# Optimization experiments

Measured on AMD Instinct MI355X. Metric: run time of the kernel, lower is better.

The kernel has to match this reference:

```python
"""One inference step of a hybrid decoder trunk (DEPTH layers, parallel head groups, Hymba-style).

Each layer:
  h = RMSNorm(x); proj = h @ w_in, whose columns are split between two head groups:
    (A) multi-scale causal pooling mixer: 4 channel groups with trailing windows 2/4/8/16
        (cumulative-sum form, mean over available positions minus the token itself),
        then a per-group linear map and a learned per-channel scale;
    (B) RWKV-7 time mixer: 16 heads of 64, token shift, data-dependent decay,
        generalised delta-rule matrix state S <- S diag(w) + (S a) b^T + v k^T, y = S r,
        per-head GroupNorm, r*k bonus term, output gate.
  x = x + concat(A, B) @ w_out
  x = x + SwiGLU(RMSNorm(x))
Final RMSNorm.

Inputs:
  x_prompt    (BATCH, SEQ, D_MODEL)          new sequences at positions 0..SEQ-1
  x_sample    (DEC_BATCH, DEC_SEQ, D_MODEL)  new tokens at positions PAST_LEN..PAST_LEN+DEC_SEQ-1
  state_pool  (DEPTH, DEC_BATCH, POOL_HIST, POOL_WIDTH)             last 15 pooling-mixer input rows
  state_shift (DEPTH, DEC_BATCH, SHIFT_WIDTH)                       last projected RWKV row (token shift)
  state_wkv   (DEPTH, DEC_BATCH, N_HEADS, HEAD_DIM, HEAD_DIM)       RWKV-7 matrix state [value, key]
  followed by the layer weights.
Outputs (tuple):
  y_prompt          (BATCH, SEQ, D_MODEL)
  y_sample          (DEC_BATCH, DEC_SEQ, D_MODEL)
  new_pool_prompt   (DEPTH, BATCH, POOL_HIST, POOL_WIDTH)
  new_shift_prompt  (DEPTH, BATCH, SHIFT_WIDTH)
  new_wkv_prompt    (DEPTH, BATCH, N_HEADS, HEAD_DIM, HEAD_DIM)
  new_pool_sample   (DEPTH, DEC_BATCH, POOL_HIST, POOL_WIDTH)
  new_shift_sample  (DEPTH, DEC_BATCH, SHIFT_WIDTH)
  new_wkv_sample    (DEPTH, DEC_BATCH, N_HEADS, HEAD_DIM, HEAD_DIM)
"""
import jax
import jax.numpy as jnp
from jax import lax

D_MODEL = 2048
BATCH = 4
SEQ = 2048
DEPTH = 1
DEC_BATCH = 128
DEC_SEQ = 1
PAST_LEN = 16384

MIX_WIDTH = D_MODEL
POOL_WIDTH = MIX_WIDTH // 2
RWKV_WIDTH = MIX_WIDTH - POOL_WIDTH
POOL_WINDOWS = (2, 4, 8, 16)
N_POOL_GROUPS = len(POOL_WINDOWS)
POOL_GROUP = POOL_WIDTH // N_POOL_GROUPS
POOL_HIST = max(POOL_WINDOWS) - 1
HEAD_DIM = 64
N_HEADS = RWKV_WIDTH // HEAD_DIM
DECAY_RANK = 64
AAA_RANK = 64
GATE_RANK = 160
SHIFT_WIDTH = 3 * RWKV_WIDTH + DECAY_RANK + AAA_RANK + GATE_RANK
PROJ_WIDTH = POOL_WIDTH + SHIFT_WIDTH
D_FF = ((8 * D_MODEL + 3 * 256 - 1) // (3 * 256)) * 256
RMS_EPS = 1e-6
GN_EPS = 64e-5
NORM_EPS_SQ = 1e-24


def rmsnorm(x, g):
    x32 = x.astype(jnp.float32)
    y = x32 * lax.rsqrt(jnp.mean(x32 * x32, axis=-1, keepdims=True) + RMS_EPS)
    return (y * g.astype(jnp.float32)).astype(x.dtype)


def pool_mixer(u, prev, start, w_pool, pool_scale):
    B, T, _ = u.shape
    full = jnp.concatenate([prev.astype(u.dtype), u], axis=1)
    cs = jnp.pad(jnp.cumsum(full.astype(jnp.float32), axis=1), ((0, 0), (1, 0), (0, 0)))
    pos = (start + jnp.arange(T)).astype(jnp.float32)
    end = POOL_HIST + 1
    means = []
    for g, w in enumerate(POOL_WINDOWS):
        c = slice(g * POOL_GROUP, (g + 1) * POOL_GROUP)
        s = cs[:, end:end + T, c] - cs[:, end - w:end - w + T, c]
        cnt = jnp.minimum(pos + 1.0, float(w))
        means.append(s / cnt[None, :, None])
    pooled = jnp.concatenate(means, axis=-1) - u.astype(jnp.float32)
    pooled = pooled.reshape(B, T, N_POOL_GROUPS, POOL_GROUP)
    out = jnp.einsum('btgc,gcd->btgd', pooled, w_pool.astype(jnp.float32))
    out = out.reshape(B, T, POOL_WIDTH) * pool_scale.astype(jnp.float32)
    return out, full[:, -POOL_HIST:]


def wkv_scan(state0, r, decay, k, v, aa, bb):
    def step(S, inp):
        r_t, w_t, k_t, v_t, a_t, b_t = inp
        Sa = jnp.einsum('bhvk,bhk->bhv', S, a_t)
        S = S * w_t[:, :, None, :] + Sa[..., None] * b_t[:, :, None, :] + v_t[..., None] * k_t[:, :, None, :]
        y = jnp.einsum('bhvk,bhk->bhv', S, r_t)
        return S, y
    xs = (jnp.moveaxis(r, 1, 0), jnp.moveaxis(decay, 1, 0), jnp.moveaxis(k, 1, 0),
          jnp.moveaxis(v, 1, 0), jnp.moveaxis(aa, 1, 0), jnp.moveaxis(bb, 1, 0))
    S, ys = lax.scan(step, state0, xs)
    return jnp.moveaxis(ys, 0, 1), S


def rwkv7_mixer(p, shift_prev, wkv_prev, mu_shift, w0, w2, a0, a2, g2, k_k, k_a, r_k, gn_w, gn_b):
    B, T, _ = p.shape
    C = RWKV_WIDTH
    f32 = jnp.float32
    p32 = p.astype(f32)
    p_prev = jnp.concatenate([shift_prev.astype(f32)[:, None, :], p32[:, :-1]], axis=1)
    pm = p32 + (p_prev - p32) * mu_shift.astype(f32)
    r = pm[..., :C]
    k = pm[..., C:2 * C]
    v = pm[..., 2 * C:3 * C]
    o = 3 * C
    wd = pm[..., o:o + DECAY_RANK]
    o = o + DECAY_RANK
    ad = pm[..., o:o + AAA_RANK]
    o = o + AAA_RANK
    gd = pm[..., o:o + GATE_RANK]
    w = -jax.nn.softplus(-(w0.astype(f32) + jnp.tanh(wd) @ w2.astype(f32))) - 0.5
    decay = jnp.exp(-jnp.exp(w))
    a = jax.nn.sigmoid(a0.astype(f32) + ad @ a2.astype(f32))
    gate = jax.nn.sigmoid(gd) @ g2.astype(f32)
    kk = (k * k_k.astype(f32)).reshape(B, T, N_HEADS, HEAD_DIM)
    kk = kk * lax.rsqrt(jnp.maximum(jnp.sum(kk * kk, axis=-1, keepdims=True), NORM_EPS_SQ))
    k = k * (1.0 + (a - 1.0) * k_a.astype(f32))
    rh = r.reshape(B, T, N_HEADS, HEAD_DIM)
    kh = k.reshape(B, T, N_HEADS, HEAD_DIM)
    vh = v.reshape(B, T, N_HEADS, HEAD_DIM)
    ah = a.reshape(B, T, N_HEADS, HEAD_DIM)
    dh = decay.reshape(B, T, N_HEADS, HEAD_DIM)
    y, wkv_new = wkv_scan(wkv_prev.astype(f32), rh, dh, kh, vh, -kk, kk * ah)
    mu = jnp.mean(y, axis=-1, keepdims=True)
    var = jnp.mean(jnp.square(y - mu), axis=-1, keepdims=True)
    yn = ((y - mu) * lax.rsqrt(var + GN_EPS)).reshape(B, T, C) * gn_w.astype(f32) + gn_b.astype(f32)
    bonus = jnp.sum(rh * kh * r_k.astype(f32), axis=-1, keepdims=True) * vh
    out = (yn + bonus.reshape(B, T, C)) * gate
    return out, p[:, -1], wkv_new


def mixer_block(x, pool_prev, shift_prev, wkv_prev, start, norm_mix, w_in, w_pool, pool_scale,
                mu_shift, w0, w2, a0, a2, g2, k_k, k_a, r_k, gn_w, gn_b, w_out):
    h = rmsnorm(x, norm_mix)
    proj = jnp.einsum('btd,de->bte', h, w_in)
    pool_out, pool_new = pool_mixer(proj[..., :POOL_WIDTH], pool_prev, start, w_pool, pool_scale)
    rwkv_out, shift_new, wkv_new = rwkv7_mixer(proj[..., POOL_WIDTH:], shift_prev, wkv_prev, mu_shift,
                                               w0, w2, a0, a2, g2, k_k, k_a, r_k, gn_w, gn_b)
    mix = jnp.concatenate([pool_out, rwkv_out], axis=-1).astype(x.dtype)
    x = x + jnp.einsum('btc,cd->btd', mix, w_out)
    return x, pool_new, shift_new, wkv_new.astype(wkv_prev.dtype)


def swiglu_ffn(x, norm_ffn, w_gate, w_up, w_down):
    h = rmsnorm(x, norm_ffn)
    u = jax.nn.silu(h @ w_gate) * (h @ w_up)
    return x + u @ w_down


def setup_inputs(seed: int = 0) -> dict:
    key = jax.random.key(seed)
    ks = list(jax.random.split(key, 32))

    def nrm(i, shape, scale):
        return scale * jax.random.normal(ks[i], shape, jnp.float32)

    C = RWKV_WIDTH
    n = jnp.arange(C, dtype=jnp.float32) / (C - 1)
    w0_base = -6.0 + 5.0 * n ** 0.85 + 0.5
    return {
        "x_prompt": nrm(0, (BATCH, SEQ, D_MODEL), 1.0),
        "x_sample": nrm(1, (DEC_BATCH, DEC_SEQ, D_MODEL), 1.0),
        "state_pool": nrm(2, (DEPTH, DEC_BATCH, POOL_HIST, POOL_WIDTH), 1.0),
        "state_shift": nrm(3, (DEPTH, DEC_BATCH, SHIFT_WIDTH), 1.0),
        "state_wkv": nrm(4, (DEPTH, DEC_BATCH, N_HEADS, HEAD_DIM, HEAD_DIM), 0.5),
        "norm_mix": 1.0 + nrm(5, (DEPTH, D_MODEL), 0.02),
        "w_in": nrm(6, (DEPTH, D_MODEL, PROJ_WIDTH), D_MODEL ** -0.5),
        "w_pool": nrm(7, (DEPTH, N_POOL_GROUPS, POOL_GROUP, POOL_GROUP), POOL_GROUP ** -0.5),
        "pool_scale": 1.0 + nrm(8, (DEPTH, POOL_WIDTH), 0.1),
        "mu_shift": jax.random.uniform(ks[9], (DEPTH, SHIFT_WIDTH), jnp.float32),
        "w0": w0_base[None, :] + nrm(10, (DEPTH, C), 0.1),
        "w2": nrm(11, (DEPTH, DECAY_RANK, C), 0.5 * DECAY_RANK ** -0.5),
        "a0": nrm(12, (DEPTH, C), 0.1),
        "a2": nrm(13, (DEPTH, AAA_RANK, C), AAA_RANK ** -0.5),
        "g2": nrm(14, (DEPTH, GATE_RANK, C), GATE_RANK ** -0.5),
        "k_k": 0.85 + nrm(15, (DEPTH, C), 0.02),
        "k_a": 1.0 + nrm(16, (DEPTH, C), 0.02),
        "r_k": nrm(17, (DEPTH, N_HEADS, HEAD_DIM), 0.1),
        "gn_w": 1.0 + nrm(18, (DEPTH, C), 0.02),
        "gn_b": nrm(19, (DEPTH, C), 0.02),
        "w_out": nrm(20, (DEPTH, MIX_WIDTH, D_MODEL), MIX_WIDTH ** -0.5),
        "norm_ffn": 1.0 + nrm(21, (DEPTH, D_MODEL), 0.02),
        "w_gate": nrm(22, (DEPTH, D_MODEL, D_FF), D_MODEL ** -0.5),
        "w_up": nrm(23, (DEPTH, D_MODEL, D_FF), D_MODEL ** -0.5),
        "w_down": nrm(24, (DEPTH, D_FF, D_MODEL), D_FF ** -0.5),
        "norm_final": 1.0 + nrm(25, (D_MODEL,), 0.02),
    }


def reference(x_prompt, x_sample, state_pool, state_shift, state_wkv, norm_mix, w_in, w_pool,
              pool_scale, mu_shift, w0, w2, a0, a2, g2, k_k, k_a, r_k, gn_w, gn_b, w_out,
              norm_ffn, w_gate, w_up, w_down, norm_final):
    def run_group(x, pool_st, shift_st, wkv_st, start):
        pools, shifts, wkvs = [], [], []
        for l in range(DEPTH):
            x, p_new, s_new, w_new = mixer_block(
                x, pool_st[l], shift_st[l], wkv_st[l], start, norm_mix[l], w_in[l], w_pool[l],
                pool_scale[l], mu_shift[l], w0[l], w2[l], a0[l], a2[l], g2[l], k_k[l], k_a[l],
                r_k[l], gn_w[l], gn_b[l], w_out[l])
            x = swiglu_ffn(x, norm_ffn[l], w_gate[l], w_up[l], w_down[l])
            pools.append(p_new)
            shifts.append(s_new)
            wkvs.append(w_new)
        return rmsnorm(x, norm_final), jnp.stack(pools), jnp.stack(shifts), jnp.stack(wkvs)

    B = x_prompt.shape[0]
    pool0 = jnp.zeros((DEPTH, B, POOL_HIST, POOL_WIDTH), x_prompt.dtype)
    shift0 = jnp.zeros((DEPTH, B, SHIFT_WIDTH), x_prompt.dtype)
    wkv0 = jnp.zeros((DEPTH, B, N_HEADS, HEAD_DIM, HEAD_DIM), state_wkv.dtype)
    y_prompt, new_pool_prompt, new_shift_prompt, new_wkv_prompt = run_group(x_prompt, pool0, shift0, wkv0, 0)
    y_sample, new_pool_sample, new_shift_sample, new_wkv_sample = run_group(
        x_sample, state_pool, state_shift, state_wkv, PAST_LEN)
    return (y_prompt, y_sample, new_pool_prompt, new_shift_prompt, new_wkv_prompt,
            new_pool_sample, new_shift_sample, new_wkv_sample)
```

## Files before the change

kernel.hip:

```cpp
#include <hip/hip_runtime.h>
#include <hip/hip_cooperative_groups.h>
#include <cstdio>
namespace cg = cooperative_groups;

#define LAS __attribute__((address_space(3)))
typedef unsigned short bf16_t;
typedef short bf16x8 __attribute__((ext_vector_type(8)));
typedef float f32x4 __attribute__((ext_vector_type(4)));
typedef float f32x2 __attribute__((ext_vector_type(2)));
typedef unsigned u32x4 __attribute__((ext_vector_type(4)));
typedef unsigned u32x2 __attribute__((ext_vector_type(2)));

constexpr int D = 2048, TT = 2048, MPR = 8192, MSA = 128, MV = 8320, MPAD = 8448;
constexpr int PW = 1024, SW = 3360, PJ = 4384, PJP = 4608, DFF = 5632, CW = 1024, NH = 16;
constexpr int NTHR = 512, LDS_BYTES = 131072;
constexpr float RMS_EPS = 1e-6f, GN_EPS = 64e-5f;

constexpr size_t WS_WIN = 0;
constexpr size_t WS_WOUT = WS_WIN + (size_t)PJP * D * 2;
constexpr size_t WS_WGU = WS_WOUT + (size_t)D * D * 2;
constexpr size_t WS_WDN = WS_WGU + (size_t)2 * DFF * D * 2;
constexpr size_t WS_WPOOL = WS_WDN + (size_t)D * DFF * 2;
constexpr size_t WS_WLORA = WS_WPOOL + (size_t)4 * 256 * 256 * 2;
constexpr size_t WS_R1 = WS_WLORA + (size_t)3 * 1024 * 256 * 2;
constexpr size_t WS_PROJ = WS_R1 + (size_t)MPAD * D * 2;
constexpr size_t WS_A = WS_PROJ + (size_t)MPAD * PJP * 2;
constexpr size_t WS_GATE = WS_A + (size_t)MPAD * CW * 2;
constexpr size_t WS_MIX = WS_GATE + (size_t)MPAD * CW * 2;
constexpr size_t WS_ROWSQ = WS_MIX + (size_t)MPAD * D * 2;
constexpr size_t WS_BONUS = WS_ROWSQ + (size_t)2 * MPAD * 4;
constexpr size_t WS_BAR = WS_BONUS + (size_t)MV * NH * 4;
constexpr size_t WS_END = WS_BAR + 4096;
static_assert((size_t)MPAD * DFF * 2 <= (WS_MIX - WS_PROJ), "U must fit in proj+a+gate");
constexpr size_t R1_POOLED = 0, R1_L = (size_t)MPAD * PW * 2;
constexpr int KS6 = 8, KS8 = 11;
static_assert((size_t)KS6 * MSA * D * 4 <= (size_t)MPAD * CW * 2 && (size_t)KS8 * MSA * D * 4 <= (size_t)MPAD * D * 2, "partial buffers alias WS_A / WS_R1");

constexpr size_t OUT_Y = 0;
constexpr size_t OUT_POOLP = (size_t)MV * D;
constexpr size_t OUT_SHIFTP = OUT_POOLP + (size_t)4 * 15 * PW;
constexpr size_t OUT_WKVP = OUT_SHIFTP + (size_t)4 * SW;
constexpr size_t OUT_POOLS = OUT_WKVP + (size_t)4 * NH * 64 * 64;
constexpr size_t OUT_SHIFTS = OUT_POOLS + (size_t)MSA * 15 * PW;
constexpr size_t OUT_WKVS = OUT_SHIFTS + (size_t)MSA * SW;
constexpr size_t SCR_Y = 0;
constexpr size_t SCR_DEC = (size_t)MPR * CW;
static_assert(SCR_DEC + (size_t)MV * CW <= OUT_POOLP, "scratch must fit in the y region");

struct Params { const float* in[26]; float* out; unsigned char* ws; int multi; int phase; };

__device__ __forceinline__ float bf2f(unsigned b) { return __uint_as_float(b << 16); }
__device__ __forceinline__ unsigned f2bf(float f) { unsigned u = __float_as_uint(f); u += 0x7FFFu + ((u >> 16) & 1u); return u >> 16; }
__device__ __forceinline__ unsigned pk_bf16(float lo, float hi) { unsigned r; asm volatile("v_cvt_pk_bf16_f32 %0, %1, %2" : "=v"(r) : "v"(lo), "v"(hi)); return r; }
template <int CTRL> __device__ __forceinline__ float dpp(float x) { return __int_as_float(__builtin_amdgcn_update_dpp(0, __float_as_int(x), CTRL, 0xF, 0xF, true)); }
__device__ __forceinline__ float red16(float x) {
    x += dpp<0x128>(x); x += dpp<0x124>(x); x += dpp<0x4E>(x); x += dpp<0xB1>(x); return x;
}
__device__ __forceinline__ float wsum(float x) { x = red16(x); x += __shfl_xor(x, 16); x += __shfl_xor(x, 32); return x; }
__device__ __forceinline__ float fma_(float a, float b, float c) { float d; asm("v_fma_f32 %0, %1, %2, %3" : "=v"(d) : "v"(a), "v"(b), "v"(c)); return d; }
__device__ __forceinline__ f32x2 pkmul_(f32x2 a, f32x2 b) { f32x2 d; asm("v_pk_mul_f32 %0, %1, %2" : "=v"(d) : "v"(a), "v"(b)); return d; }
__device__ __forceinline__ f32x2 pkfma_(f32x2 a, f32x2 b, f32x2 c) { f32x2 d; asm("v_pk_fma_f32 %0, %1, %2, %3" : "=v"(d) : "v"(a), "v"(b), "v"(c)); return d; }
__device__ __forceinline__ f32x2 pkfma_b(f32x2 a, f32x2 s, f32x2 c) { f32x2 d; asm("v_pk_fma_f32 %0, %1, %2, %3 op_sel_hi:[1,0,1]" : "=v"(d) : "v"(a), "v"(s), "v"(c)); return d; }
__device__ __forceinline__ f32x2 lo2(f32x4 v) { return __builtin_shufflevector(v, v, 0, 1); }
__device__ __forceinline__ f32x2 hi2(f32x4 v) { return __builtin_shufflevector(v, v, 2, 3); }
__device__ __forceinline__ float mul_(float a, float b) { float d; asm("v_mul_f32 %0, %1, %2" : "=v"(d) : "v"(a), "v"(b)); return d; }
__device__ __forceinline__ float sigmoidf_(float x) { return 1.0f / (1.0f + __expf(-x)); }

#define WG_BAR() do { asm volatile("s_waitcnt lgkmcnt(0)" ::: "memory"); __builtin_amdgcn_s_barrier(); asm volatile("" ::: "memory"); } while (0)

__device__ __forceinline__ void grid_bar(unsigned* ctr, unsigned target) {
    asm volatile("s_waitcnt vmcnt(0) lgkmcnt(0)" ::: "memory");
    __syncthreads();
    if (threadIdx.x == 0) {
        __builtin_amdgcn_fence(__ATOMIC_RELEASE, "agent");
        asm volatile("s_waitcnt vmcnt(0)" ::: "memory");
        __hip_atomic_fetch_add(ctr, 1u, __ATOMIC_RELAXED, __HIP_MEMORY_SCOPE_AGENT);
        while (__hip_atomic_load(ctr, __ATOMIC_RELAXED, __HIP_MEMORY_SCOPE_AGENT) < target) __builtin_amdgcn_s_sleep(4);
        __builtin_amdgcn_fence(__ATOMIC_ACQUIRE, "agent");
        asm volatile("s_waitcnt vmcnt(0)" ::: "memory");
    }
    __syncthreads();
}

namespace pg8 {
constexpr int BM = 256, BK = 64, HALF = 128, HTB = HALF * BK * 2, NXCD = 8, WGM = 8;
__device__ __forceinline__ int lds_byte(int r, int c) { const int st = (r >> 4) * 2 + (c >> 5), rr = r & 15, cc = c & 31, ob = rr * 64 + cc * 2; return st * 1024 + (ob ^ (((ob >> 9) & 1) << 5)); }
__device__ __forceinline__ void stage_rc(int b, int& R, int& C) { const int st = b / 1024, sb = b % 1024, swz = sb ^ (((sb >> 9) & 1) << 5); R = (st >> 1) * 16 + swz / 64; C = (st & 1) * 32 + (swz % 64) / 2; }
__device__ __forceinline__ int perm32(int rho) { const int n = rho >> 4, i = rho & 15; return 8 * (i >> 2) + 4 * n + (i & 3); }
struct Unit { int pm, pn, ks, koff; };
struct Gemm { const bf16_t* A; const bf16_t* Bt; int lda, ldb, K; };
struct StaticOrder {
    int nM, nN, nwg, G, c;
    __device__ void init(int M, int N, int G_, int c_) { nM = M / BM; nN = N / BM; nwg = nM * nN; G = G_; c = c_; }
    __device__ bool next(int i, Unit& u) const {
        const long L = (long)i * G + c; if (L >= nwg) return false;
        int wgid = (int)L; { const int q = nwg / NXCD, r = nwg % NXCD, xcd = wgid % NXCD, off = wgid / NXCD; wgid = (xcd < r ? xcd * (q + 1) : r * (q + 1) + (xcd - r) * q) + off; }
        const int nig = WGM * nN, gid = wgid / nig, fm = gid * WGM, gsz = (nM - fm) < WGM ? (nM - fm) : WGM;
        u.pm = fm + ((wgid % nig) % gsz); u.pn = (wgid % nig) / gsz; u.ks = 0; u.koff = 0; return true;
    }
};
struct SplitKOrder {
    int nN, nks, pm, kchunk, G, c;
    __device__ bool next(int i, Unit& u) const { const long L = (long)i * G + c; if (L >= (long)nN * nks) return false;
        u.pm = pm; u.pn = (int)(L % nN); u.ks = (int)(L / nN); u.koff = u.ks * kchunk; return true; }
};

template <class Epi, class Sched>
__device__ __forceinline__ void gemm_phase(LAS unsigned char* lds, const Gemm g, const Sched& S, const Epi& E) {
    const int tid = threadIdx.x, wid = __builtin_amdgcn_readfirstlane(tid >> 6), lane = tid & 63, wr = wid >> 2, wc = wid & 3, fr = lane & 15, fq = lane >> 4;
    const int K = g.K, nt = K / BK;
    unsigned voffA[2], voffB[2];
#pragma unroll
    for (int i = 0; i < 2; ++i) { int R, C; stage_rc(tid * 16 + i * 8192, R, C); const int Rb = Epi::PERM ? ((R & ~31) + perm32(R & 31)) : R;
        voffA[i] = (unsigned)(R * g.lda + C) * 2u; voffB[i] = (unsigned)(Rb * g.ldb + C) * 2u; }
    const size_t kstep = (size_t)(BK * 2);
    const size_t hstepA = (size_t)HALF * g.lda * 2, hstepB = (size_t)HALF * g.ldb * 2;
    const size_t tstepA = 2 * hstepA, tstepB = 2 * hstepB;
    const unsigned ldsw = (unsigned)wid * 1024u;
    const int aoff = lds_byte(wr * 64 + fr, fq * 8), boff = lds_byte(wc * 32 + fr, fq * 8);
#define PG8_SA(b, h) (((b) * 2 + (h)) * HTB)
#define PG8_SB(b, h) ((4 + (b) * 2 + (h)) * HTB)
#define PG8_STAGE(bufoff, gbase, voff) do { _Pragma("unroll") for (int _i = 0; _i < 2; ++_i) \
        __builtin_amdgcn_global_load_lds((const unsigned*)((const char*)(gbase) + (voff)[_i]), (LAS unsigned*)(lds + (bufoff) + ldsw + _i * 8192), 16, 0, 0); } while (0)
#define PG8_LDA(dst, b, h) do { _Pragma("unroll") for (int m = 0; m < 4; ++m) _Pragma("unroll") for (int k = 0; k < 2; ++k) dst[m][k] = *(const LAS bf16x8*)(lds + PG8_SA(b, h) + aoff + m * 2048 + k * 1024); } while (0)
#define PG8_LDB(dst, b, h) do { _Pragma("unroll") for (int n = 0; n < 2; ++n) _Pragma("unroll") for (int k = 0; k < 2; ++k) dst[n][k] = *(const LAS bf16x8*)(lds + PG8_SB(b, h) + boff + n * 2048 + k * 1024); } while (0)
#define PG8_MMA(ai, bj, At, Bt) do { __builtin_amdgcn_s_setprio(1); _Pragma("unroll") for (int m = 0; m < 4; ++m) _Pragma("unroll") for (int n = 0; n < 2; ++n) _Pragma("unroll") for (int k = 0; k < 2; ++k) \
        acc[ai][bj][m][n] = __builtin_amdgcn_mfma_f32_16x16x32_bf16(Bt[n][k], At[m][k], acc[ai][bj][m][n], 0, 0, 0); __builtin_amdgcn_s_setprio(0); } while (0)
#define PG8_WAIT_V(n) asm volatile("s_waitcnt vmcnt(" #n ")" ::: "memory")
#define PG8_WAIT_L(n) asm volatile("s_waitcnt lgkmcnt(" #n ")" ::: "memory")
#define PG8_BAR __builtin_amdgcn_s_barrier()
#define PG8_SCHED __builtin_amdgcn_sched_barrier(0)
    Unit cur, nxt; int ui = 0;
    if (!S.next(0, cur)) return;
    f32x4 acc[2][2][4][2];
#pragma unroll
    for (int a = 0; a < 2; ++a)
#pragma unroll
        for (int b = 0; b < 2; ++b)
#pragma unroll
            for (int m = 0; m < 4; ++m)
#pragma unroll
                for (int n = 0; n < 2; ++n) acc[a][b][m][n] = (f32x4){0.f, 0.f, 0.f, 0.f};
    bf16x8 At[4][2], B0[2][2], B1[2][2];
    const char* cA = (const char*)g.A + (size_t)cur.pm * tstepA + (size_t)cur.koff * 2; const char* cB = (const char*)g.Bt + (size_t)cur.pn * tstepB + (size_t)cur.koff * 2;
    PG8_STAGE(PG8_SB(0, 0), cB, voffB); PG8_STAGE(PG8_SA(0, 0), cA, voffA); PG8_STAGE(PG8_SB(0, 1), cB + hstepB, voffB); PG8_STAGE(PG8_SA(0, 1), cA + hstepA, voffA);
    if (wr == 1) PG8_BAR;
    PG8_WAIT_V(4); PG8_BAR;
    PG8_STAGE(PG8_SB(1, 0), cB + kstep, voffB); PG8_STAGE(PG8_SA(1, 0), cA + kstep, voffA); PG8_STAGE(PG8_SB(1, 1), cB + hstepB + kstep, voffB);
    PG8_WAIT_V(6); PG8_BAR;
    for (;;) {
        const bool has_next = S.next(ui + 1, nxt);
// ... 208 lines not shown
    float* buf;
    __device__ __forceinline__ void operator()(const f32x4 (&acc)[2][2][4][2], const Unit& u, int wr, int wc, int fr, int fq) const {
        const int col0 = u.pn * 256 + wc * 32 + 4 * fq;
#pragma unroll
        for (int m = 0; m < 4; ++m) {
            const int lrow = wr * 64 + m * 16 + fr;
            float* p = buf + ((size_t)u.ks * MSA + lrow) * D + col0;
#pragma unroll
            for (int bj = 0; bj < 2; ++bj)
#pragma unroll
                for (int n = 0; n < 2; ++n) *(f32x4*)(p + bj * 128 + n * 16) = acc[0][bj][m][n];
        }
    }
};

template <int RM> __device__ __forceinline__ int rowmap(int n) { return RM == 0 ? n : (RM == 1 ? ((n >> 7) * 256 + (n & 127)) : ((n >> 7) * 256 + 128 + (n & 127))); }
template <int RM>
__device__ __forceinline__ void transpose_bf16(const float* src, int Ksrc, int Nsrc, int ld, bf16_t* dst, int Kdst, int Ndst, int rot, int vgw, int gws) {
    const int lane = threadIdx.x & 63, gw = (vgw + rot) % gws;
    const int nn = Ndst / 64, ntile = nn * (Kdst / 64);
    for (int t = gw; t < ntile; t += gws) {
        const int k0 = (t / nn) * 64, n = (t % nn) * 64 + lane;
        const bool nok = n < Nsrc;
        const float* sp = src + (nok ? n : 0);
        float v[64];
        const float mskn = nok ? 1.f : 0.f;
#pragma unroll
        for (int j = 0; j < 64; ++j) { const int k = k0 + j; v[j] = sp[(size_t)(k < Ksrc ? k : Ksrc - 1) * ld]; }
#pragma unroll
        for (int j = 0; j < 64; ++j) v[j] *= ((k0 + j) < Ksrc ? mskn : 0.f);
        bf16_t* dp = dst + (size_t)rowmap<RM>(n) * Kdst + k0;
#pragma unroll
        for (int q8 = 0; q8 < 8; ++q8) { u32x4 w; w.x = pk_bf16(v[q8 * 8 + 0], v[q8 * 8 + 1]); w.y = pk_bf16(v[q8 * 8 + 2], v[q8 * 8 + 3]); w.z = pk_bf16(v[q8 * 8 + 4], v[q8 * 8 + 5]); w.w = pk_bf16(v[q8 * 8 + 6], v[q8 * 8 + 7]);
            *(u32x4*)(dp + q8 * 8) = w; }
    }
}
template <int CTRL> __device__ __forceinline__ float dpp_(float x) { return __int_as_float(__builtin_amdgcn_update_dpp(0, __float_as_int(x), CTRL, 0xF, 0xF, true)); }
__device__ __forceinline__ float red8(float x) { x += dpp_<0x141>(x); x += dpp_<0xB1>(x); x += dpp_<0x4E>(x); return x; }

template <int W>
__device__ __forceinline__ void pool_block_prompt(const bf16_t* proj, bf16_t* pooled, int b, int t0, int c) {
    float ux[15 + W], uy[15 + W]; unsigned raw[15 + W];
#pragma unroll
    for (int j = 0; j < 15 + W; ++j) {
        const int t = t0 - (W - 1) + j;
        raw[j] = *(const unsigned*)(proj + (size_t)(b * TT + (t < 0 ? 0 : t)) * PJP + c);
    }
#pragma unroll
    for (int j = 0; j < 15 + W; ++j) {
        const int t = t0 - (W - 1) + j; const float zm = t < 0 ? 0.f : 1.f;
        ux[j] = bf2f(raw[j] & 0xffffu) * zm; uy[j] = bf2f(raw[j] >> 16) * zm;
    }
#pragma unroll
    for (int i = 0; i < 16; ++i) {
        const int t = t0 + i; float sx = 0.f, sy = 0.f;
#pragma unroll
        for (int j = 0; j < W; ++j) { sx += ux[i + j]; sy += uy[i + j]; }
        const float inv = 1.0f / (float)(t + 1 < W ? t + 1 : W);
        const float px = sx * inv - ux[i + W - 1], py = sy * inv - uy[i + W - 1];
        *(unsigned*)(pooled + (size_t)(b * TT + t) * PW + c) = pk_bf16(px, py);
    }
}

__global__ void __launch_bounds__(NTHR) hymba_fwd(Params P) {
    extern __shared__ __attribute__((aligned(16))) unsigned char lds_raw[];
    LAS unsigned char* lds = (LAS unsigned char*)lds_raw;
    const int G = gridDim.x, bid = blockIdx.x, gthreads = G * NTHR, gwaves = G * 8;
#define PHASE_IDS int tid = threadIdx.x; asm volatile("" : "+v"(tid)); const int lane = tid & 63, wave = tid >> 6, gtid = bid * NTHR + tid, gwave = bid * 8 + wave; (void)lane; (void)wave; (void)gtid; (void)gwave;
    unsigned char* ws = P.ws; float* out = P.out;
    const float* x_prompt = P.in[0]; const float* x_sample = P.in[1]; const float* state_pool = P.in[2]; const float* state_shift = P.in[3]; const float* state_wkv = P.in[4];
    const float* norm_mix = P.in[5]; const float* w_in = P.in[6]; const float* w_pool = P.in[7]; const float* pool_scale = P.in[8]; const float* mu_shift = P.in[9];
    const float* w0 = P.in[10]; const float* w2 = P.in[11]; const float* a0 = P.in[12]; const float* a2 = P.in[13]; const float* g2 = P.in[14];
    const float* k_k = P.in[15]; const float* k_a = P.in[16]; const float* r_k = P.in[17]; const float* gn_w = P.in[18]; const float* gn_b = P.in[19];
    const float* w_out = P.in[20]; const float* norm_ffn = P.in[21]; const float* w_gate = P.in[22]; const float* w_up = P.in[23]; const float* w_down = P.in[24]; const float* norm_final = P.in[25];
    bf16_t* WinT = (bf16_t*)(ws + WS_WIN); bf16_t* WoutT = (bf16_t*)(ws + WS_WOUT); bf16_t* WguT = (bf16_t*)(ws + WS_WGU); bf16_t* WdnT = (bf16_t*)(ws + WS_WDN);
    bf16_t* WpoolT = (bf16_t*)(ws + WS_WPOOL); bf16_t* WloraT = (bf16_t*)(ws + WS_WLORA);
    bf16_t* Hb = (bf16_t*)(ws + WS_R1); bf16_t* Pooled = (bf16_t*)(ws + WS_R1 + R1_POOLED); bf16_t* Lb = (bf16_t*)(ws + WS_R1 + R1_L); bf16_t* H2 = (bf16_t*)(ws + WS_R1);
    bf16_t* Proj = (bf16_t*)(ws + WS_PROJ); bf16_t* Ub = (bf16_t*)(ws + WS_PROJ); bf16_t* Ab = (bf16_t*)(ws + WS_A); bf16_t* Gb = (bf16_t*)(ws + WS_GATE);
    bf16_t* Mix = (bf16_t*)(ws + WS_MIX); float* rowsq1 = (float*)(ws + WS_ROWSQ); float* Bonus = (float*)(ws + WS_BONUS);
    unsigned* barctr = (unsigned*)(ws + WS_BAR);
    float* Yb = out + SCR_Y; float* Dec = out + SCR_DEC;
    float* Part6 = (float*)(ws + WS_A);
    float* Part8 = (float*)(ws + WS_R1);
    unsigned nbar = 0;
#ifndef P3SEL
#define P3SEL 15
#endif
#ifndef PHASE_MASK
#define PHASE_MASK 0x3ff
#endif
#define IN(k) (((PHASE_MASK >> (k)) & 1) && (!P.multi || P.phase == (k)))
#define SEAM() do { if (!P.multi) { ++nbar; grid_bar(barctr, nbar * (unsigned)G); } } while (0)

    if (IN(0)) {
        PHASE_IDS
        transpose_bf16<0>(w_in, D, PJ, PJ, WinT, D, PJP, 0, gwave, gwaves);
        transpose_bf16<0>(w_out, D, D, D, WoutT, D, D, 256, gwave, gwaves);
        for (int g = 0; g < 4; ++g) transpose_bf16<0>(w_pool + (size_t)g * 65536, 256, 256, 256, WpoolT + (size_t)g * 65536, 256, 256, 1280 + g * 16, gwave, gwaves);
        transpose_bf16<0>(w2, 64, CW, CW, WloraT, 256, CW, 1344, gwave, gwaves);
        transpose_bf16<0>(a2, 64, CW, CW, WloraT + (size_t)CW * 256, 256, CW, 1408, gwave, gwaves);
        transpose_bf16<0>(g2, 160, CW, CW, WloraT + (size_t)2 * CW * 256, 256, CW, 1472, gwave, gwaves);
        for (int i = gtid; i < MPAD; i += gthreads) rowsq1[i] = 0.f;
        for (int m = gwave; m < MPAD; m += gwaves) {
            bf16_t* hr = Hb + (size_t)m * D;
            if (m < MV) {
                const float* xr = m < MPR ? x_prompt + (size_t)m * D : x_sample + (size_t)(m - MPR) * D;
                f32x4 v[8]; float s = 0.f;
#pragma unroll
                for (int i = 0; i < 8; ++i) v[i] = *(const f32x4*)(xr + (i * 64 + lane) * 4);
#pragma unroll
                for (int i = 0; i < 8; ++i) s += (v[i][0] * v[i][0] + v[i][1] * v[i][1]) + (v[i][2] * v[i][2] + v[i][3] * v[i][3]);
                s = wsum(s); const float rstd = rsqrtf(s * (1.0f / D) + RMS_EPS);
#pragma unroll
                for (int i = 0; i < 8; ++i) { const int c = (i * 64 + lane) * 4; const f32x4 gg = *(const f32x4*)(norm_mix + c); const f32x4 o = v[i] * rstd * gg;
                    u32x2 w; w.x = pk_bf16(o[0], o[1]); w.y = pk_bf16(o[2], o[3]); *(u32x2*)(hr + c) = w; }
            } else {
#pragma unroll
                for (int i = 0; i < 8; ++i) *(u32x2*)(hr + (i * 64 + lane) * 4) = (u32x2){0u, 0u};
            }
        }
    }
    if (P.multi == 2) cg::this_grid().sync();
    SEAM();

    if (IN(1)) {
        PHASE_IDS
        pg8::Gemm g{Hb, WinT, D, D, D}; pg8::StaticOrder S; S.init(MPAD, PJP, G, bid);
        EpiBf16<0> E{Proj, PJP, 0, nullptr};
        pg8::gemm_phase(lds, g, S, E);
    }
    SEAM();

    if (IN(2)) {
        PHASE_IDS
        for (int rb = bid; rb < MPR / 16; rb += G) {
            const int b = rb >> 7, t0 = (rb & 127) * 16, c = tid * 2, gq = tid >> 7;
            if (gq == 0) pool_block_prompt<2>(Proj, Pooled, b, t0, c);
            else if (gq == 1) pool_block_prompt<4>(Proj, Pooled, b, t0, c);
            else if (gq == 2) pool_block_prompt<8>(Proj, Pooled, b, t0, c);
            else pool_block_prompt<16>(Proj, Pooled, b, t0, c);
        }
        for (int b = bid; b < MSA; b += G) {
            const int c = tid * 2, W = 2 << (tid >> 7);
            const unsigned v = *(const unsigned*)(Proj + (size_t)(MPR + b) * PJP + c); const float ux = bf2f(v & 0xffffu), uy = bf2f(v >> 16);
            float sx = ux, sy = uy;
            for (int j = 1; j < W; ++j) { const f32x2 p = *(const f32x2*)(state_pool + ((size_t)b * 15 + 15 - j) * PW + c); sx += p[0]; sy += p[1]; }
            const float inv = 1.0f / (float)W;
            *(unsigned*)(Pooled + (size_t)(MPR + b) * PW + c) = pk_bf16(sx * inv - ux, sy * inv - uy);
            float* np = out + OUT_POOLS + (size_t)b * 15 * PW;
            for (int j = 0; j < 14; ++j) *(f32x2*)(np + (size_t)j * PW + c) = *(const f32x2*)(state_pool + ((size_t)b * 15 + j + 1) * PW + c);
            *(f32x2*)(np + (size_t)14 * PW + c) = (f32x2){ux, uy};
        }
        {
            constexpr int NIT = MV * 144;
            for (int base = gtid; base < NIT; base += 3 * gthreads) {
                unsigned cv[3], pv[3]; f32x2 mu[3]; int mm[3], cpo[3], sg[3], pcs[3]; bool val[3];
#pragma unroll
                for (int u = 0; u < 3; ++u) {
                    const int idx = base + u * gthreads; val[u] = idx < NIT; const int id2 = val[u] ? idx : 0;
                    const int m = id2 / 144, jp = id2 - m * 144, seg = jp < 32 ? 0 : (jp < 64 ? 1 : 2);
                    const int j = (jp - (seg == 0 ? 0 : (seg == 1 ? 32 : 64))) * 2, pc = (seg == 0 ? 3072 : (seg == 1 ? 3136 : 3200)) + j;
                    mm[u] = m; sg[u] = seg; cpo[u] = seg * 256 + j; pcs[u] = pc;
                    const int mprev = (m >= MPR || (m & (TT - 1)) == 0) ? m : m - 1;
                    cv[u] = *(const unsigned*)(Proj + (size_t)m * PJP + PW + pc);
                    pv[u] = *(const unsigned*)(Proj + (size_t)mprev * PJP + PW + pc);
                    mu[u] = *(const f32x2*)(mu_shift + pc);
                }
#pragma unroll
                for (int u = 0; u < 3; ++u) {
                    const int m = mm[u]; const float cx = bf2f(cv[u] & 0xffffu), cy = bf2f(cv[u] >> 16);
                    const float fm = (m & (TT - 1)) == 0 ? 0.f : 1.f;
                    float px = bf2f(pv[u] & 0xffffu) * fm, py = bf2f(pv[u] >> 16) * fm;
                    if (m >= MPR) { const f32x2 p = *(const f32x2*)(state_shift + (size_t)(m - MPR) * SW + pcs[u]); px = p[0]; py = p[1]; }
                    float vx = cx + (px - cx) * mu[u][0], vy = cy + (py - cy) * mu[u][1];
                    if (sg[u] == 0) { vx = tanhf(vx); vy = tanhf(vy); } else if (sg[u] == 2) { vx = sigmoidf_(vx); vy = sigmoidf_(vy); }
                    if (val[u]) *(unsigned*)(Lb + (size_t)m * 768 + cpo[u]) = pk_bf16(vx, vy);
                }
            }
        }
        for (int i = gtid; i < 4 * SW; i += gthreads) { const int b = i / SW, j = i - b * SW; out[OUT_SHIFTP + i] = bf2f(Proj[(size_t)(b * TT + TT - 1) * PJP + PW + j]); }
        for (int i = gtid; i < MSA * SW; i += gthreads) { const int b = i / SW, j = i - b * SW; out[OUT_SHIFTS + i] = bf2f(Proj[(size_t)(MPR + b) * PJP + PW + j]); }
        for (int i = gtid; i < 4 * 15 * PW; i += gthreads) { const int b = i / (15 * PW), r = i - b * 15 * PW, j = r / PW, c = r - j * PW; out[OUT_POOLP + i] = bf2f(Proj[(size_t)(b * TT + TT - 15 + j) * PJP + c]); }
    }
    SEAM();

    if (IN(3)) {
        PHASE_IDS
#pragma clang loop unroll(disable)
        for (int job = 0; job < 7; ++job) {
            const bool pool = job < 4; const int sgm = job - 4;
            pg8::Gemm g{pool ? Pooled + job * 256 : Lb + sgm * 256, pool ? WpoolT + (size_t)job * 65536 : WloraT + (size_t)sgm * CW * 256, pool ? PW : 768, 256, 256};
            const int rot = pool ? job * 33 : (sgm == 0 ? 132 : (sgm == 1 ? 8 : 140));
            pg8::StaticOrder S; S.init(MPAD, pool ? 256 : CW, G, (bid + G - rot % G) % G);
            EpiP3 E{pool ? 0 : (sgm == 0 ? 2 : (sgm == 1 ? 1 : 0)), pool ? Mix : (sgm == 1 ? Ab : Gb), Dec, pool ? D : CW, pool ? job * 256 : 0,
                    pool ? pool_scale : (sgm == 0 ? w0 : (sgm == 1 ? a0 : (const float*)nullptr))};
            pg8::gemm_phase(lds, g, S, E);
        }
    }
    SEAM();

    if (IN(4)) {
        PHASE_IDS
        LAS float* ldf = (LAS float*)lds;
        constexpr int REC = 392, TB = 16, NPS = TB / 4;
        for (int unit = bid; unit < 256; unit += G) {
            const int s = unit >> 2, b = s >> 4, h = s & 15, q = unit & 3;
            const int wv = __builtin_amdgcn_readfirstlane(tid >> 6);
            if (wv < 2) {
              const int crow = wv * 8 + (lane >> 3), kq = lane & 7; const bool first8 = kq == 0;
              f32x2 S2[4];
#pragma unroll
              for (int e = 0; e < 4; ++e) S2[e] = (f32x2){0.f, 0.f};
              const LAS float* recq0 = ldf + kq * 8; const LAS float* recv0 = ldf + 320 + q * 16 + crow;
              float* yp = Yb + (size_t)(b * TT + 7 - kq) * CW + h * 64 + q * 16 + crow;
              WG_BAR();
              for (int blk = 0; blk < TT / TB; ++blk) {
                    const int bo = (blk & 1) * (TB * REC);
                    const LAS float* recq = recq0 + bo; const LAS float* recv = recv0 + bo; const LAS float* recs = ldf + bo + 384;
                    f32x4 av0 = *(const LAS f32x4*)(recq), av1 = *(const LAS f32x4*)(recq + 4), bv0 = *(const LAS f32x4*)(recq + 64), bv1 = *(const LAS f32x4*)(recq + 68);
                    f32x4 dw0 = *(const LAS f32x4*)(recq + 128), dw1 = *(const LAS f32x4*)(recq + 132), kt0 = *(const LAS f32x4*)(recq + 192), kt1 = *(const LAS f32x4*)(recq + 196);
                    f32x4 wr0 = *(const LAS f32x4*)(recq + 256), wr1 = *(const LAS f32x4*)(recq + 260);
                    float vv = recv[0]; f32x2 sc = *(const LAS f32x2*)(recs);
                    float yacc = 0.f;
#pragma unroll
                    for (int st = 0; st < TB; ++st) {
                        const f32x4 a0 = av0, a1 = av1, b0 = bv0, b1 = bv1, d0 = dw0, d1 = dw1, k0 = kt0, k1 = kt1, w0_ = wr0, w1_ = wr1; const float vv_ = vv; const f32x2 sc_ = sc;
                        if (st + 1 < TB) {
                            const int o = (st + 1) * REC;
                            av0 = *(const LAS f32x4*)(recq + o); av1 = *(const LAS f32x4*)(recq + o + 4); bv0 = *(const LAS f32x4*)(recq + o + 64); bv1 = *(const LAS f32x4*)(recq + o + 68);
                            dw0 = *(const LAS f32x4*)(recq + o + 128); dw1 = *(const LAS f32x4*)(recq + o + 132); kt0 = *(const LAS f32x4*)(recq + o + 192); kt1 = *(const LAS f32x4*)(recq + o + 196);
                            wr0 = *(const LAS f32x4*)(recq + o + 256); wr1 = *(const LAS f32x4*)(recq + o + 260);
                            vv = recv[o]; sc = *(const LAS f32x2*)(recs + o);
                        }
                        const f32x2 pa = pkfma_(S2[3], hi2(a1), pkfma_(S2[2], lo2(a1), pkfma_(S2[1], hi2(a0), pkmul_(S2[0], lo2(a0)))));
                        const f32x2 py = pkfma_(S2[3], hi2(w1_), pkfma_(S2[2], lo2(w1_), pkfma_(S2[1], hi2(w0_), pkmul_(S2[0], lo2(w0_)))));
                        float da = pa[0] + pa[1], dy = py[0] + py[1];
                        da = red8(da); dy = red8(dy);
                        const float y = dy + da * sc_[0] + vv_ * sc_[1];
                        { f32x2 dab, vvb; dab[0] = da; dab[1] = da; vvb[0] = vv_; vvb[1] = vv_;
                          S2[0] = pkfma_b(lo2(k0), vvb, pkfma_b(lo2(b0), dab, pkmul_(S2[0], lo2(d0)))); S2[1] = pkfma_b(hi2(k0), vvb, pkfma_b(hi2(b0), dab, pkmul_(S2[1], hi2(d0))));
                          S2[2] = pkfma_b(lo2(k1), vvb, pkfma_b(lo2(b1), dab, pkmul_(S2[2], lo2(d1)))); S2[3] = pkfma_b(hi2(k1), vvb, pkfma_b(hi2(b1), dab, pkmul_(S2[3], hi2(d1)))); }
                        const float sh = __int_as_float(__builtin_amdgcn_update_dpp(__float_as_int(y), __float_as_int(yacc), 0x111, 0xF, 0xF, false));
                        yacc = first8 ? y : sh;
                        if ((st & 7) == 7) yp[(size_t)(blk * TB + (st - 7)) * CW] = yacc;
                        asm volatile("" ::: "memory");
                    }
                    WG_BAR();
              }
              float* so = out + OUT_WKVP + ((size_t)(b * NH + h) * 64 + q * 16 + crow) * 64 + kq * 8;
              *(f32x4*)so = (f32x4){S2[0][0], S2[0][1], S2[1][0], S2[1][1]}; *(f32x4*)(so + 4) = (f32x4){S2[2][0], S2[2][1], S2[3][0], S2[3][1]};
            } else if (wv == 4 || wv == 5) {
              constexpr int CT_PER = 5632, CT_ALL = 3 * CT_PER;
              float cvv[32]; int ctile = unit * 2 + (wv - 4), cph = 0;
#define CONV_LOAD16(P0_) do { if (ctile < CT_ALL) { const int m_ = ctile / CT_PER, r_ = ctile - m_ * CT_PER; const float* sp_; unsigned ld_; \
                    if (m_ < 2) { sp_ = (m_ == 0 ? w_gate : w_up) + (size_t)((r_ / 88) * 32) * DFF + (r_ % 88) * 64; ld_ = DFF; } \
                    else { sp_ = w_down + (size_t)((r_ >> 5) * 32) * D + (r_ & 31) * 64; ld_ = D; } \
                    _Pragma("unroll") for (int j_ = (P0_); j_ < (P0_) + 16; ++j_) cvv[j_] = sp_[(unsigned)j_ * ld_ + lane]; } } while (0)
#define CONV_STORE() do { if (ctile < CT_ALL) { const int m_ = ctile / CT_PER, r_ = ctile - m_ * CT_PER; bf16_t* dp_; \
                    if (m_ < 2) { const int k0_ = (r_ / 88) * 32, n_ = (r_ % 88) * 64 + lane; dp_ = WguT + (size_t)((n_ >> 7) * 256 + (m_ == 1 ? 128 : 0) + (n_ & 127)) * D + k0_; } \
                    else { const int k0_ = (r_ >> 5) * 32, n_ = (r_ & 31) * 64 + lane; dp_ = WdnT + (size_t)n_ * DFF + k0_; } \
                    _Pragma("unroll") for (int q8_ = 0; q8_ < 4; ++q8_) { u32x4 w_; w_.x = pk_bf16(cvv[q8_ * 8 + 0], cvv[q8_ * 8 + 1]); w_.y = pk_bf16(cvv[q8_ * 8 + 2], cvv[q8_ * 8 + 3]); \
                        w_.z = pk_bf16(cvv[q8_ * 8 + 4], cvv[q8_ * 8 + 5]); w_.w = pk_bf16(cvv[q8_ * 8 + 6], cvv[q8_ * 8 + 7]); *(u32x4*)(dp_ + q8_ * 8) = w_; } \
                    ctile += 512; } } while (0)
              WG_BAR();
// ... 139 lines not shown
            const int row = MPR + r; float s = 0.f;
#pragma unroll
            for (int i = 0; i < 8; ++i) {
                const int c = (i * 64 + lane) * 4; f32x4 x1 = *(const f32x4*)(x_sample + (size_t)r * D + c);
#pragma unroll
                for (int ks = 0; ks < KS6; ++ks) x1 = x1 + *(const f32x4*)(Part6 + ((size_t)ks * MSA + r) * D + c);
                *(f32x4*)(out + (size_t)row * D + c) = x1;
                s += (x1[0] * x1[0] + x1[1] * x1[1]) + (x1[2] * x1[2] + x1[3] * x1[3]);
                const f32x4 hv = x1 * *(const f32x4*)(norm_ffn + c);
                u32x2 w; w.x = pk_bf16(hv[0], hv[1]); w.y = pk_bf16(hv[2], hv[3]); *(u32x2*)(H2 + (size_t)row * D + c) = w;
            }
            s = wsum(s); if (lane == 0) rowsq1[row] = s;
        }
    }
    SEAM();

    if (IN(7)) {
        PHASE_IDS
        pg8::Gemm g{H2, WguT, D, D, D}; pg8::StaticOrder S; S.init(MPAD, 2 * DFF, G, bid);
        EpiGU E{Ub, rowsq1};
        pg8::gemm_phase(lds, g, S, E);
    }
    SEAM();

    if (IN(8)) {
        PHASE_IDS
        { pg8::Gemm g{Ub, WdnT, DFF, DFF, DFF}; pg8::StaticOrder S; S.init(MPR, D, G, bid);
          EpiDown E{out}; pg8::gemm_phase(lds, g, S, E); }
        { pg8::Gemm g{Ub, WdnT, DFF, DFF, 512}; pg8::SplitKOrder S{8, KS8, 32, 512, G, bid};
          EpiPartial E{Part8}; pg8::gemm_phase(lds, g, S, E); }
    }
    SEAM();

    if (IN(9)) {
        PHASE_IDS
        for (int row = gwave; row < MV; row += gwaves) {
            float* p = out + (size_t)row * D; f32x4 v[8]; float s = 0.f;
#pragma unroll
            for (int i = 0; i < 8; ++i) v[i] = *(const f32x4*)(p + (i * 64 + lane) * 4);
            if (row >= MPR) {
#pragma unroll
                for (int i = 0; i < 8; ++i)
#pragma unroll
                    for (int ks = 0; ks < KS8; ++ks) v[i] = v[i] + *(const f32x4*)(Part8 + ((size_t)ks * MSA + (row - MPR)) * D + (i * 64 + lane) * 4);
            }
#pragma unroll
            for (int i = 0; i < 8; ++i) s += (v[i][0] * v[i][0] + v[i][1] * v[i][1]) + (v[i][2] * v[i][2] + v[i][3] * v[i][3]);
            s = wsum(s); const float rstd = rsqrtf(s * (1.0f / D) + RMS_EPS);
#pragma unroll
            for (int i = 0; i < 8; ++i) { const int c = (i * 64 + lane) * 4; *(f32x4*)(p + c) = v[i] * rstd * *(const f32x4*)(norm_final + c); }
        }
    }
#undef IN
#undef SEAM
}

#ifndef HY_MULTI
#define HY_MULTI 0
#endif
#ifndef HY_REP
#define HY_REP 0
#endif
extern "C" void kernel_launch(void* const* d_in, const int* in_sizes, int n_in, void* d_out, int out_size, void* d_ws, size_t ws_size, hipStream_t stream) {
    static int grid = 0;
    if (grid == 0) {
        if (n_in != 26 || ws_size < WS_END) { fprintf(stderr, "kernel_launch: need 26 inputs and >= %zu bytes of workspace (got %d, %zu)\n", (size_t)WS_END, n_in, ws_size); grid = -1; return; }
        int dev = 0, cus = 0, per_cu = 0;
        hipGetDevice(&dev); hipDeviceGetAttribute(&cus, hipDeviceAttributeMultiprocessorCount, dev);
        if (hipFuncSetAttribute((const void*)hymba_fwd, hipFuncAttributeMaxDynamicSharedMemorySize, LDS_BYTES) != hipSuccess) { fprintf(stderr, "kernel_launch: hipFuncSetAttribute failed\n"); grid = -1; return; }
        if (hipOccupancyMaxActiveBlocksPerMultiprocessor(&per_cu, (const void*)hymba_fwd, NTHR, LDS_BYTES) != hipSuccess || per_cu < 1) { fprintf(stderr, "kernel_launch: occupancy query says %d\n", per_cu); per_cu = 1; }
        (void)hipGetLastError();
        grid = cus;
        if (grid > 256) grid = 256;
    }
    if (grid < 0) return;
    Params p{};
    for (int i = 0; i < 26; ++i) p.in[i] = (const float*)d_in[i];
    p.out = (float*)d_out; p.ws = (unsigned char*)d_ws;
#if HY_MULTI
    p.multi = 1;
    for (int ph = 0; ph < 10; ++ph) { p.phase = ph; for (int r = 0; r < ((HY_REP >> ph) & 1) + 1; ++r) hipLaunchKernelGGL(hymba_fwd, dim3(grid), dim3(NTHR), LDS_BYTES, stream, p); }
#else
    p.multi = 0; p.phase = 0;
    hipMemsetAsync((char*)d_ws + WS_BAR, 0, 4096, stream);
    void* args[] = {&p};
    hipError_t e = hipLaunchCooperativeKernel((const void*)hymba_fwd, dim3(grid), dim3(NTHR), args, LDS_BYTES, stream);
    if (e != hipSuccess) fprintf(stderr, "cooperative launch failed: %s (grid %d)\n", hipGetErrorString(e), grid);
#endif
}
```

Baseline: 1.466 ms.

## Replace flat grid barrier with hierarchical per-XCD barrier and vectorize state copies

The single global atomic-counter grid barrier is replaced by a two-level barrier. Blocks first count arrivals per XCD (read from the hardware XCC id), and one leader per XCD then synchronises on a top-level counter. This cuts cross-die atomic contention at every phase seam. The barrier needs a small LDS slot for cached group sizes, a larger workspace region, and a timeout escape path. The change also preloads the 15 pooling-history rows into registers, raises the token-shift unroll from 3 to 5, and writes the sample shift state as paired floats.

```diff
diff --git a/kernel.hip b/kernel.hip
--- a/kernel.hip
+++ b/kernel.hip
@@ -13,7 +13,7 @@
 
 constexpr int D = 2048, TT = 2048, MPR = 8192, MSA = 128, MV = 8320, MPAD = 8448;
 constexpr int PW = 1024, SW = 3360, PJ = 4384, PJP = 4608, DFF = 5632, CW = 1024, NH = 16;
-constexpr int NTHR = 512, LDS_BYTES = 131072;
+constexpr int NTHR = 512, LDS_BYTES = 131072 + 16, LDS_ST_OFF = 131072;
 constexpr float RMS_EPS = 1e-6f, GN_EPS = 64e-5f;
 
 constexpr size_t WS_WIN = 0;
@@ -30,7 +30,7 @@
 constexpr size_t WS_ROWSQ = WS_MIX + (size_t)MPAD * D * 2;
 constexpr size_t WS_BONUS = WS_ROWSQ + (size_t)2 * MPAD * 4;
 constexpr size_t WS_BAR = WS_BONUS + (size_t)MV * NH * 4;
-constexpr size_t WS_END = WS_BAR + 4096;
+constexpr size_t WS_END = WS_BAR + 16384;
 static_assert((size_t)MPAD * DFF * 2 <= (WS_MIX - WS_PROJ), "U must fit in proj+a+gate");
 constexpr size_t R1_POOLED = 0, R1_L = (size_t)MPAD * PW * 2;
 constexpr int KS6 = 8, KS8 = 11;
@@ -67,6 +67,74 @@
 __device__ __forceinline__ float sigmoidf_(float x) { return 1.0f / (1.0f + __expf(-x)); }
 
 #define WG_BAR() do { asm volatile("s_waitcnt lgkmcnt(0)" ::: "memory"); __builtin_amdgcn_s_barrier(); asm volatile("" ::: "memory"); } while (0)
+
+#define XB_TMO      128
+#define XB_XCNT(j)  (256  + 64 * (j))
+#define XB_XSUB(j)  (1280 + 64 * (j))
+#define XB_XGEN(j)  (2304 + 64 * (j))
+#define XB_TOP      3328
+#define XB_TOPGEN   3392
+#define XCD_BAR_WORDS 3456
+#define XB_SPIN_CAP (1u << 18)
+
+__device__ __forceinline__ unsigned xb_ld(unsigned* p)              { return __hip_atomic_load(p, __ATOMIC_RELAXED, __HIP_MEMORY_SCOPE_AGENT); }
+__device__ __forceinline__ unsigned xb_add(unsigned* p, unsigned v) { return __hip_atomic_fetch_add(p, v, __ATOMIC_RELAXED, __HIP_MEMORY_SCOPE_AGENT); }
+__device__ __forceinline__ unsigned xb_xcc_id() { return (unsigned)__builtin_amdgcn_s_getreg((3 << 11) | 20) & 0xFu; }
+#define XB_SPIN(cond, bar) do { unsigned _sp = 0; while (cond) { __builtin_amdgcn_s_sleep(1); \
+    if ((++_sp & 255u) == 0u) { if (xb_ld(&(bar)[XB_TMO])) break; if (_sp > XB_SPIN_CAP) { atomicAdd(&(bar)[XB_TMO], 1u); break; } } } } while (0)
+
+struct XcdBarrier {
+    unsigned* bar; unsigned x;
+    volatile LAS unsigned* st;
+};
+
+__device__ __forceinline__ XcdBarrier xcd_barrier_post(unsigned* bar, volatile LAS unsigned* st) {
+    XcdBarrier b; b.bar = bar; b.x = xb_xcc_id(); b.st = st;
+    if (threadIdx.x == 0) (void)xb_add(&bar[XB_XCNT(b.x)], 1u);
+    return b;
+}
+__device__ __forceinline__ void xcd_barrier_complete(unsigned* bar, unsigned x, unsigned& nloc, unsigned& nx) {
+    const unsigned G = gridDim.x * gridDim.y * gridDim.z;
+    unsigned sum, cnt, mine, sp = 0u;
+    for (;;) {
+        sum = 0u; cnt = 0u; mine = 0u;
+#pragma unroll
+        for (unsigned j = 0; j < 16; ++j) { const unsigned c = xb_ld(&bar[XB_XCNT(j)]); sum += c; cnt += (c > 0u) ? 1u : 0u; mine = (j == x) ? c : mine; }
+        if (sum == G) break;
+        __builtin_amdgcn_s_sleep(1);
+        if ((++sp & 255u) == 0u) { if (xb_ld(&bar[XB_TMO])) break; if (sp > XB_SPIN_CAP) { atomicAdd(&bar[XB_TMO], 1u); break; } }
+    }
+    nloc = mine > 0u ? mine : 1u; nx = cnt > 0u ? cnt : 1u;
+}
+
+__device__ __forceinline__ void xcd_barrier(const XcdBarrier& b) {
+    asm volatile("s_waitcnt vmcnt(0)" ::: "memory");
+    __syncthreads();
+    if (threadIdx.x == 0) {
+        unsigned* bar = b.bar;
+        __builtin_amdgcn_s_waitcnt(0);
+        unsigned nloc = b.st[0], nx = b.st[1];
+        if (nloc == 0u) { xcd_barrier_complete(bar, b.x, nloc, nx); b.st[0] = nloc; b.st[1] = nx; }
+        const unsigned old = xb_add(&bar[XB_XSUB(b.x)], 1u);
+        const unsigned gen = old / nloc;
+        if (old + 1u == (gen + 1u) * nloc) {
+            __builtin_amdgcn_fence(__ATOMIC_RELEASE, "agent");
+            asm volatile("s_waitcnt vmcnt(0)" ::: "memory");
+            const unsigned og = xb_add(&bar[XB_TOP], 1u);
+            const unsigned tg = og / nx;
+            if (og + 1u == (tg + 1u) * nx) xb_add(&bar[XB_TOPGEN], 1u);
+            else XB_SPIN(xb_ld(&bar[XB_TOPGEN]) == tg, bar);
+            __builtin_amdgcn_fence(__ATOMIC_ACQUIRE, "agent");
+            xb_add(&bar[XB_XGEN(b.x)], 1u);
+            asm volatile("s_waitcnt vmcnt(0)" ::: "memory");
+        } else {
+            XB_SPIN(xb_ld(&bar[XB_XGEN(b.x)]) == gen, bar);
+            __builtin_amdgcn_fence(__ATOMIC_ACQUIRE, "agent");
+            asm volatile("s_waitcnt vmcnt(0)" ::: "memory");
+        }
+    }
+    __syncthreads();
+}
 
 __device__ __forceinline__ void grid_bar(unsigned* ctr, unsigned target) {
     asm volatile("s_waitcnt vmcnt(0) lgkmcnt(0)" ::: "memory");
@@ -441,7 +509,9 @@
     float* Yb = out + SCR_Y; float* Dec = out + SCR_DEC;
     float* Part6 = (float*)(ws + WS_A);
     float* Part8 = (float*)(ws + WS_R1);
-    unsigned nbar = 0;
+    { LAS unsigned* st0 = (LAS unsigned*)(lds + LDS_ST_OFF); if (threadIdx.x < 2) st0[threadIdx.x] = 0u; }
+    __syncthreads();
+    const XcdBarrier xbar = xcd_barrier_post(barctr, (volatile LAS unsigned*)(lds + LDS_ST_OFF));
 #ifndef P3SEL
 #define P3SEL 15
 #endif
@@ -449,7 +519,7 @@
 #define PHASE_MASK 0x3ff
 #endif
 #define IN(k) (((PHASE_MASK >> (k)) & 1) && (!P.multi || P.phase == (k)))
-#define SEAM() do { if (!P.multi) { ++nbar; grid_bar(barctr, nbar * (unsigned)G); } } while (0)
+#define SEAM() do { if (!P.multi) xcd_barrier(xbar); } while (0)
 
     if (IN(0)) {
         PHASE_IDS
@@ -502,20 +572,25 @@
         for (int b = bid; b < MSA; b += G) {
             const int c = tid * 2, W = 2 << (tid >> 7);
             const unsigned v = *(const unsigned*)(Proj + (size_t)(MPR + b) * PJP + c); const float ux = bf2f(v & 0xffffu), uy = bf2f(v >> 16);
+            f32x2 pr[15];
+#pragma unroll
+            for (int j = 0; j < 15; ++j) pr[j] = *(const f32x2*)(state_pool + ((size_t)b * 15 + j) * PW + c);
             float sx = ux, sy = uy;
-            for (int j = 1; j < W; ++j) { const f32x2 p = *(const f32x2*)(state_pool + ((size_t)b * 15 + 15 - j) * PW + c); sx += p[0]; sy += p[1]; }
+#pragma unroll
+            for (int j = 1; j < 16; ++j) { const float mk = j < W ? 1.f : 0.f; sx += pr[15 - j][0] * mk; sy += pr[15 - j][1] * mk; }
             const float inv = 1.0f / (float)W;
             *(unsigned*)(Pooled + (size_t)(MPR + b) * PW + c) = pk_bf16(sx * inv - ux, sy * inv - uy);
             float* np = out + OUT_POOLS + (size_t)b * 15 * PW;
-            for (int j = 0; j < 14; ++j) *(f32x2*)(np + (size_t)j * PW + c) = *(const f32x2*)(state_pool + ((size_t)b * 15 + j + 1) * PW + c);
+#pragma unroll
+            for (int j = 0; j < 14; ++j) *(f32x2*)(np + (size_t)j * PW + c) = pr[j + 1];
             *(f32x2*)(np + (size_t)14 * PW + c) = (f32x2){ux, uy};
         }
         {
             constexpr int NIT = MV * 144;
-            for (int base = gtid; base < NIT; base += 3 * gthreads) {
-                unsigned cv[3], pv[3]; f32x2 mu[3]; int mm[3], cpo[3], sg[3], pcs[3]; bool val[3];
-#pragma unroll
-                for (int u = 0; u < 3; ++u) {
+            for (int base = gtid; base < NIT; base += 5 * gthreads) {
+                unsigned cv[5], pv[5]; f32x2 mu[5]; int mm[5], cpo[5], sg[5], pcs[5]; bool val[5];
+#pragma unroll
+                for (int u = 0; u < 5; ++u) {
                     const int idx = base + u * gthreads; val[u] = idx < NIT; const int id2 = val[u] ? idx : 0;
                     const int m = id2 / 144, jp = id2 - m * 144, seg = jp < 32 ? 0 : (jp < 64 ? 1 : 2);
                     const int j = (jp - (seg == 0 ? 0 : (seg == 1 ? 32 : 64))) * 2, pc = (seg == 0 ? 3072 : (seg == 1 ? 3136 : 3200)) + j;
@@ -526,7 +601,7 @@
                     mu[u] = *(const f32x2*)(mu_shift + pc);
                 }
 #pragma unroll
-                for (int u = 0; u < 3; ++u) {
+                for (int u = 0; u < 5; ++u) {
                     const int m = mm[u]; const float cx = bf2f(cv[u] & 0xffffu), cy = bf2f(cv[u] >> 16);
                     const float fm = (m & (TT - 1)) == 0 ? 0.f : 1.f;
                     float px = bf2f(pv[u] & 0xffffu) * fm, py = bf2f(pv[u] >> 16) * fm;
@@ -538,7 +613,8 @@
             }
         }
         for (int i = gtid; i < 4 * SW; i += gthreads) { const int b = i / SW, j = i - b * SW; out[OUT_SHIFTP + i] = bf2f(Proj[(size_t)(b * TT + TT - 1) * PJP + PW + j]); }
-        for (int i = gtid; i < MSA * SW; i += gthreads) { const int b = i / SW, j = i - b * SW; out[OUT_SHIFTS + i] = bf2f(Proj[(size_t)(MPR + b) * PJP + PW + j]); }
+        for (int i = gtid; i < MSA * SW / 2; i += gthreads) { const int b = i / (SW / 2), j = (i - b * (SW / 2)) * 2; const unsigned v = *(const unsigned*)(Proj + (size_t)(MPR + b) * PJP + PW + j);
+            *(f32x2*)(out + OUT_SHIFTS + (size_t)b * SW + j) = (f32x2){bf2f(v & 0xffffu), bf2f(v >> 16)}; }
         for (int i = gtid; i < 4 * 15 * PW; i += gthreads) { const int b = i / (15 * PW), r = i - b * 15 * PW, j = r / PW, c = r - j * PW; out[OUT_POOLP + i] = bf2f(Proj[(size_t)(b * TT + TT - 15 + j) * PJP + c]); }
     }
     SEAM();
@@ -844,7 +920,7 @@
     for (int ph = 0; ph < 10; ++ph) { p.phase = ph; for (int r = 0; r < ((HY_REP >> ph) & 1) + 1; ++r) hipLaunchKernelGGL(hymba_fwd, dim3(grid), dim3(NTHR), LDS_BYTES, stream, p); }
 #else
     p.multi = 0; p.phase = 0;
-    hipMemsetAsync((char*)d_ws + WS_BAR, 0, 4096, stream);
+    hipMemsetAsync((char*)d_ws + WS_BAR, 0, 16384, stream);
     void* args[] = {&p};
     hipError_t e = hipLaunchCooperativeKernel((const void*)hymba_fwd, dim3(grid), dim3(NTHR), args, LDS_BYTES, stream);
     if (e != hipSuccess) fprintf(stderr, "cooperative launch failed: %s (grid %d)\n", hipGetErrorString(e), grid);
```

After: 1.349 ms. 8.0% less time.
